# Performance work log

Measured on AMD Instinct MI355X. Metric: run time of the kernel, lower is better.

Reference implementation:

```python
"""Hybrid decoder layer (DEPTH layers, DEPTH=1 here), post-norm with DeepNorm residual scaling.

Per layer, with alpha = (2*DEPTH)**0.25:
  h <- LN1(alpha*h + 0.5*SwiGLU_1(h))          macaron first half-step channel mixer
  h <- LN2(alpha*h + Mix(h))                   parallel head-group token mixing
  h <- LN3(alpha*h + 0.5*SwiGLU_2(h))          macaron second half-step channel mixer
Mix(h): one combined input projection h @ w_in whose columns are partitioned into
  * RWKV-7 head group (20 heads x 64): r, k, v, and low-rank decay / in-context-rate / gate inputs,
    per-channel token shift, data-dependent decay, generalized delta-rule state scan,
    per-head group norm, r*k bonus, output gate;
  * dilated sliding-window attention group (12 heads x 64): q, k, v with partial rotary
    (first 16 of 64 dims, theta 5e5); every head evaluates three causal dilation branches
    (window, dilation) = (128,1), (512,4), (2048,16), keys gathered by stride, and the branch
    outputs are mixed with weights proportional to their softmax denominators;
  group outputs are concatenated (1280 + 768 = 2048) into one output projection w_out.
Inputs: x (BATCH, SEQ, D_MODEL) f32, positions (BATCH, SEQ) int32, per-layer parameters stacked
on a leading DEPTH axis. Output: (BATCH, SEQ, D_MODEL).
"""
import jax, jax.numpy as jnp
from jax import lax

D_MODEL = 2048
BATCH = 2
SEQ = 8192
DEPTH = 1

HEAD_DIM = 64
N_MIX_HEADS = D_MODEL // HEAD_DIM
ATTN_HEADS = 12
RWKV_HEADS = N_MIX_HEADS - ATTN_HEADS
ATTN_DIM = ATTN_HEADS * HEAD_DIM
RWKV_DIM = RWKV_HEADS * HEAD_DIM
DECAY_LORA = 96
ICLR_LORA = 96
GATE_LORA = 256
PROJ_DIM = 3 * RWKV_DIM + DECAY_LORA + ICLR_LORA + GATE_LORA + 3 * ATTN_DIM
DILATION_PAIRS = ((128, 1), (512, 4), (2048, 16))
ATTN_BLOCK = 128
ROPE_THETA = 500000.0
ROT_DIM = HEAD_DIM // 4
D_FF = 5632
ALPHA = (2 * DEPTH) ** 0.25
BETA = (8 * DEPTH) ** -0.25
LN_EPS = 1e-5
GN_EPS = 64e-5


def _layer_norm(x, g, b):
    xf = x.astype(jnp.float32)
    mu = jnp.mean(xf, -1, keepdims=True)
    xc = xf - mu
    var = jnp.mean(xc * xc, -1, keepdims=True)
    return (xc * lax.rsqrt(var + LN_EPS) * g + b).astype(x.dtype)


def _swiglu(x, w_gate, w_up, w_down):
    return (jax.nn.silu(x @ w_gate) * (x @ w_up)) @ w_down


def _token_shift(z, mu):
    prev = jnp.pad(z, ((0, 0), (1, 0), (0, 0)))[:, :-1]
    return z + (prev - z) * mu


def _partial_rope(x, positions):
    half = ROT_DIM // 2
    inv_freq = jnp.power(ROPE_THETA, -jnp.arange(half, dtype=jnp.float32) * (2.0 / ROT_DIM))
    ang = positions.astype(jnp.float32)[:, :, None, None] * inv_freq
    cos, sin = jnp.cos(ang), jnp.sin(ang)
    x1, x2, rest = x[..., :half], x[..., half:ROT_DIM], x[..., ROT_DIM:]
    return jnp.concatenate([x1 * cos - x2 * sin, x2 * cos + x1 * sin, rest], -1)


def _wkv7_scan(r, w, k, v, a, b):
    B_, T_, H_, N_ = r.shape

    def step(S, inp):
        r_t, w_t, k_t, v_t, a_t, b_t = inp
        S = (S * w_t[:, :, None, :]
             + jnp.einsum('bhij,bhj->bhi', S, a_t)[..., None] * b_t[:, :, None, :]
             + v_t[..., :, None] * k_t[..., None, :])
        return S, jnp.einsum('bhij,bhj->bhi', S, r_t)

    S0 = jnp.zeros((B_, H_, N_, N_), jnp.float32)
    xs = tuple(jnp.moveaxis(t, 1, 0) for t in (r, w, k, v, a, b))
    _, y = lax.scan(step, S0, xs)
    return jnp.moveaxis(y, 0, 1)


def _rwkv7_mix(r, k, v, w_lo, a_lo, g_lo, mu_r, mu_k, mu_v, mu_w, mu_a, mu_g,
               w0, w2, a0, a2, g2, k_k, k_a, r_k, gn_g, gn_b):
    f32 = jnp.float32
    B_, T_, _ = r.shape
    r = _token_shift(r, mu_r.astype(f32))
    k = _token_shift(k, mu_k.astype(f32))
    v = _token_shift(v, mu_v.astype(f32))
    w_lo = _token_shift(w_lo, mu_w.astype(f32))
    a_lo = _token_shift(a_lo, mu_a.astype(f32))
    g_lo = _token_shift(g_lo, mu_g.astype(f32))
    w = -jax.nn.softplus(-(w0.astype(f32) + jnp.tanh(w_lo) @ w2.astype(f32))) - 0.5
    decay = jnp.exp(-jnp.exp(w))
    a = jax.nn.sigmoid(a0.astype(f32) + a_lo @ a2.astype(f32))
    g = jax.nn.sigmoid(g_lo) @ g2.astype(f32)

    def heads(t):
        return t.reshape(B_, T_, RWKV_HEADS, HEAD_DIM)

    kk = heads(k * k_k.astype(f32))
    kk = kk / jnp.maximum(jnp.sqrt(jnp.sum(kk * kk, -1, keepdims=True)), 1e-12)
    k = k * (1.0 + (a - 1.0) * k_a.astype(f32))
    rh, kh, vh, ah = heads(r), heads(k), heads(v), heads(a)
    y = _wkv7_scan(rh, heads(decay), kh, vh, -kk, kk * ah)
    mu = jnp.mean(y, -1, keepdims=True)
    yc = y - mu
    var = jnp.mean(yc * yc, -1, keepdims=True)
    yn = (yc * lax.rsqrt(var + GN_EPS)).reshape(B_, T_, RWKV_DIM) * gn_g.astype(f32) + gn_b.astype(f32)
    bonus = jnp.sum(rh * kh * r_k.astype(f32), -1, keepdims=True) * vh
    return (yn + bonus.reshape(B_, T_, RWKV_DIM)) * g


def _dilated_branch(q, k, v, window, dilation):
    B_, H_, S_, E_ = q.shape
    span = window // dilation
    unit = dilation * ATTN_BLOCK
    Sp = -(-S_ // unit) * unit
    L = Sp // dilation
    nb = L // ATTN_BLOCK
    pad = ((0, 0), (0, 0), (0, Sp - S_), (0, 0))

    def to_blocks(t):
        t = jnp.pad(t, pad).reshape(B_, H_, L, dilation, E_)
        return jnp.swapaxes(t, 2, 3).reshape(B_, H_, dilation, nb, ATTN_BLOCK, E_)

    def with_prev(t):
        prev = jnp.concatenate([jnp.zeros_like(t[:, :, :, :1]), t[:, :, :, :-1]], axis=3)
        return jnp.concatenate([prev, t], axis=4)

    qb = to_blocks(q)
    kw = with_prev(to_blocks(k))
    vw = with_prev(to_blocks(v))
    s = jnp.einsum('bhrnqe,bhrnke->bhrnqk', qb, kw) * (E_ ** -0.5)
    qi = jnp.arange(ATTN_BLOCK)[:, None] + ATTN_BLOCK
    kj = jnp.arange(2 * ATTN_BLOCK)[None, :]
    rel = qi - kj
    band = (rel >= 0) & (rel <= span)
    valid = band[None] & ((jnp.arange(nb)[:, None, None] > 0) | (kj[None] >= ATTN_BLOCK))
    s = jnp.where(valid, s, -jnp.inf)
    m = jnp.max(s, -1, keepdims=True)
    p = jnp.exp(s - m)
    den = jnp.sum(p, -1, keepdims=True)
    o = jnp.einsum('bhrnqk,bhrnke->bhrnqe', p, vw) / den
    lse = (m + jnp.log(den))[..., 0]
    o = jnp.swapaxes(o.reshape(B_, H_, dilation, L, E_), 2, 3).reshape(B_, H_, Sp, E_)[:, :, :S_]
    lse = jnp.swapaxes(lse.reshape(B_, H_, dilation, L), 2, 3).reshape(B_, H_, Sp)[:, :, :S_]
    return o, lse


def _dilated_attention(q, k, v, positions):
    B_, T_, _ = q.shape

    def heads(t):
        return t.reshape(B_, T_, ATTN_HEADS, HEAD_DIM)

    q = jnp.swapaxes(_partial_rope(heads(q), positions), 1, 2)
    k = jnp.swapaxes(_partial_rope(heads(k), positions), 1, 2)
    v = jnp.swapaxes(heads(v), 1, 2)
    outs, lses = zip(*[_dilated_branch(q, k, v, w, d) for (w, d) in DILATION_PAIRS])
    wts = jax.nn.softmax(jnp.stack(lses), axis=0)
    o = jnp.einsum('gbht,gbhte->bthe', wts, jnp.stack(outs))
    return o.reshape(B_, T_, ATTN_DIM)


def _hybrid_mixer(h, positions, w_in, mu_r, mu_k, mu_v, mu_w, mu_a, mu_g, w0, w2, a0, a2, g2,
                  k_k, k_a, r_k, gn_g, gn_b, w_out):
    proj = (h @ w_in).astype(jnp.float32)
    widths = (RWKV_DIM, RWKV_DIM, RWKV_DIM, DECAY_LORA, ICLR_LORA, GATE_LORA, ATTN_DIM, ATTN_DIM, ATTN_DIM)
    cuts = [sum(widths[:i + 1]) for i in range(len(widths) - 1)]
    r, k, v, w_lo, a_lo, g_lo, qa, ka, va = jnp.split(proj, cuts, axis=-1)
    y_rwkv = _rwkv7_mix(r, k, v, w_lo, a_lo, g_lo, mu_r, mu_k, mu_v, mu_w, mu_a, mu_g,
                        w0, w2, a0, a2, g2, k_k, k_a, r_k, gn_g, gn_b)
    y_attn = _dilated_attention(qa, ka, va, positions)
    y = jnp.concatenate([y_rwkv, y_attn], -1).astype(h.dtype)
    return y @ w_out


def setup_inputs(seed: int = 0) -> dict:
    key = jax.random.key(seed)
    keys = jax.random.split(key, 32)
    counter = iter(range(32))
    f32 = jnp.float32

    def nk():
        return keys[next(counter)]

    def normal(shape, scale):
        return jax.random.normal(nk(), shape, f32) * scale

    def unif(shape, lo, hi):
        return jax.random.uniform(nk(), shape, f32, lo, hi)

    Ld = DEPTH
    x = normal((BATCH, SEQ, D_MODEL), 1.0)
    offsets = jax.random.randint(nk(), (BATCH, 1), 0, 1024)
    positions = (offsets + jnp.arange(SEQ)[None, :]).astype(jnp.int32)
    return {
        "x": x,
        "positions": positions,
        "ffn1_w_gate": normal((Ld, D_MODEL, D_FF), D_MODEL ** -0.5),
        "ffn1_w_up": normal((Ld, D_MODEL, D_FF), D_MODEL ** -0.5),
        "ffn1_w_down": normal((Ld, D_FF, D_MODEL), BETA * D_FF ** -0.5),
        "ln1_g": 1.0 + normal((Ld, D_MODEL), 0.02),
        "ln1_b": normal((Ld, D_MODEL), 0.02),
        "w_in": normal((Ld, D_MODEL, PROJ_DIM), D_MODEL ** -0.5),
        "mu_r": unif((Ld, RWKV_DIM), 0.0, 1.0),
        "mu_k": unif((Ld, RWKV_DIM), 0.0, 1.0),
        "mu_v": unif((Ld, RWKV_DIM), 0.0, 1.0),
        "mu_w": unif((Ld, DECAY_LORA), 0.0, 1.0),
        "mu_a": unif((Ld, ICLR_LORA), 0.0, 1.0),
        "mu_g": unif((Ld, GATE_LORA), 0.0, 1.0),
        "w0": unif((Ld, RWKV_DIM), -6.5, -1.5),
        "w2": normal((Ld, DECAY_LORA, RWKV_DIM), 0.5 * DECAY_LORA ** -0.5),
        "a0": normal((Ld, RWKV_DIM), 0.1),
        "a2": normal((Ld, ICLR_LORA, RWKV_DIM), ICLR_LORA ** -0.5),
        "g2": normal((Ld, GATE_LORA, RWKV_DIM), GATE_LORA ** -0.5),
        "k_k": 0.85 + normal((Ld, RWKV_DIM), 0.05),
        "k_a": 1.0 + normal((Ld, RWKV_DIM), 0.05),
        "r_k": normal((Ld, RWKV_HEADS, HEAD_DIM), 0.1),
        "gn_g": 1.0 + normal((Ld, RWKV_DIM), 0.02),
        "gn_b": normal((Ld, RWKV_DIM), 0.02),
        "w_out": normal((Ld, D_MODEL, D_MODEL), BETA * D_MODEL ** -0.5),
        "ln2_g": 1.0 + normal((Ld, D_MODEL), 0.02),
        "ln2_b": normal((Ld, D_MODEL), 0.02),
        "ffn2_w_gate": normal((Ld, D_MODEL, D_FF), D_MODEL ** -0.5),
        "ffn2_w_up": normal((Ld, D_MODEL, D_FF), D_MODEL ** -0.5),
        "ffn2_w_down": normal((Ld, D_FF, D_MODEL), BETA * D_FF ** -0.5),
        "ln3_g": 1.0 + normal((Ld, D_MODEL), 0.02),
        "ln3_b": normal((Ld, D_MODEL), 0.02),
    }


def reference(x, positions, ffn1_w_gate, ffn1_w_up, ffn1_w_down, ln1_g, ln1_b, w_in,
              mu_r, mu_k, mu_v, mu_w, mu_a, mu_g, w0, w2, a0, a2, g2, k_k, k_a, r_k,
              gn_g, gn_b, w_out, ln2_g, ln2_b, ffn2_w_gate, ffn2_w_up, ffn2_w_down, ln3_g, ln3_b):
    h = x
    for l in range(DEPTH):
        h = _layer_norm(ALPHA * h + 0.5 * _swiglu(h, ffn1_w_gate[l], ffn1_w_up[l], ffn1_w_down[l]),
                        ln1_g[l], ln1_b[l])
        mix = _hybrid_mixer(h, positions, w_in[l], mu_r[l], mu_k[l], mu_v[l], mu_w[l], mu_a[l], mu_g[l],
                            w0[l], w2[l], a0[l], a2[l], g2[l], k_k[l], k_a[l], r_k[l],
                            gn_g[l], gn_b[l], w_out[l])
        h = _layer_norm(ALPHA * h + mix, ln2_g[l], ln2_b[l])
        h = _layer_norm(ALPHA * h + 0.5 * _swiglu(h, ffn2_w_gate[l], ffn2_w_up[l], ffn2_w_down[l]),
                        ln3_g[l], ln3_b[l])
    return h
```

## Files before the change

kernel.hip:

```cpp
#include <hip/hip_runtime.h>
#include <hip/hip_cooperative_groups.h>
#include <cstdio>
namespace cg = cooperative_groups;

#ifndef N_LAUNCH_MODE
#define N_LAUNCH_MODE 1
#endif

#define LAS __attribute__((address_space(3)))
typedef unsigned short bf16_t;
typedef short bf16x8 __attribute__((ext_vector_type(8)));
typedef float f32x4 __attribute__((ext_vector_type(4)));
typedef float f32x2 __attribute__((ext_vector_type(2)));
typedef unsigned u32x4 __attribute__((ext_vector_type(4)));
typedef unsigned u32x2 __attribute__((ext_vector_type(2)));

constexpr int T_ = 8192, B_ = 2, M_ = B_ * T_, D_ = 2048, FF_ = 5632;
constexpr int RW_ = 1280, NHR_ = 20, NHA_ = 12, AD_ = 768;
constexpr int NIN_ = 6656;
constexpr float ALPHA_ = 1.189207115002721f;
constexpr float LN_EPS_ = 1e-5f, GN_EPS_ = 64e-5f;
constexpr int NPHASE = 15;
constexpr int LDS_BYTES = 131072;

constexpr size_t MiB = 1048576ull;
constexpr size_t WS_HF = 0;
constexpr size_t WS_WIN = 128 * MiB;
constexpr size_t WS_WOUT = 154 * MiB;
constexpr size_t WS_WLORA = 290 * MiB + 262144;
constexpr size_t WS_WGU = 164 * MiB;
constexpr size_t WS_WD = 208 * MiB;
constexpr size_t WS_XB = 230 * MiB;
constexpr size_t WS_H = 294 * MiB;
constexpr size_t WS_PRKV = 294 * MiB;
constexpr size_t WS_PLORA = 438 * MiB;
constexpr size_t WS_PV = 470 * MiB;
constexpr size_t WS_XLORA = 414 * MiB;
constexpr size_t WS_LW = 164 * MiB;
constexpr size_t WS_LA = 204 * MiB;
constexpr size_t WS_LG = 164 * MiB;
constexpr size_t WS_Y = 248 * MiB;
constexpr size_t WS_LSE = 288 * MiB;
constexpr size_t WS_O = 438 * MiB;
constexpr size_t WS_Z2 = 294 * MiB;
constexpr size_t DO_PQ = 0, DO_PK = 24 * MiB, DO_VT = 48 * MiB, DO_YY = 0;

struct Params {
    const float* in[32];
    float* out;
    unsigned char* ws;
    int ph_lo, ph_hi;
};

__device__ __forceinline__ bf16_t f2bf(float f) { unsigned u = __float_as_uint(f); u += 0x7FFFu + ((u >> 16) & 1u); return (bf16_t)(u >> 16); }
__device__ __forceinline__ float bf2f(bf16_t b) { return __uint_as_float(((unsigned)b) << 16); }
__device__ __forceinline__ unsigned cvt_pk_bf16(float lo, float hi) { unsigned r; asm("v_cvt_pk_bf16_f32 %0, %1, %2" : "=v"(r) : "v"(lo), "v"(hi)); return r; }
__device__ __forceinline__ float bflo(unsigned w) { return __uint_as_float(w << 16); }
__device__ __forceinline__ float bfhi(unsigned w) { return __uint_as_float(w & 0xffff0000u); }
template <int CTRL> __device__ __forceinline__ float dppf(float x) { return __builtin_bit_cast(float, __builtin_amdgcn_update_dpp(0, __builtin_bit_cast(int, x), CTRL, 0xf, 0xf, false)); }
__device__ __forceinline__ int tidx() { int t = threadIdx.x; asm volatile("" : "+v"(t)); return t; }
__device__ __forceinline__ float red16(float x) {
    x += dppf<0xB1>(x); x += dppf<0x4E>(x); x += dppf<0x141>(x); x += dppf<0x128>(x); return x;
}
__device__ __forceinline__ float wave_sum(float x) {
#pragma unroll
    for (int o = 32; o >= 1; o >>= 1) x += __shfl_xor(x, o);
    return x;
}

namespace pg8 {
constexpr int BM = 256, BK = 64, HALF = 128, HTB = HALF * BK * 2, STAGE_BYTES = 8 * HTB, NXCD = 8, WGM = 8;
__device__ __forceinline__ int lds_byte(int r, int c) { const int st = (r >> 4) * 2 + (c >> 5), rr = r & 15, cc = c & 31, ob = rr * 64 + cc * 2; return st * 1024 + (ob ^ (((ob >> 9) & 1) << 5)); }
__device__ __forceinline__ void stage_rc(int b, int& R, int& C) { const int st = b / 1024, sb = b % 1024, swz = sb ^ (((sb >> 9) & 1) << 5); R = (st >> 1) * 16 + swz / 64; C = (st & 1) * 32 + (swz % 64) / 2; }
__device__ __forceinline__ int perm32(int rho) { const int n = rho >> 4, i = rho & 15; return 8 * (i >> 2) + 4 * n + (i & 3); }
struct Unit { int pm, pn; };
struct Gemm { const bf16_t* A; const bf16_t* Bt; int M, N, K, lda, ldb; };
struct StaticOrder {
    int nM, nN, nwg, G, c;
    __device__ void init(int M, int N, int G_, int c_) { nM = M / BM; nN = N / BM; nwg = nM * nN; G = G_; c = c_; }
    __device__ bool next(int i, Unit& u) const {
        const long L = (long)i * G + c; if (L >= nwg) return false;
        int wgid = (int)L; { const int q = nwg / NXCD, r = nwg % NXCD, xcd = wgid % NXCD, off = wgid / NXCD; wgid = (xcd < r ? xcd * (q + 1) : r * (q + 1) + (xcd - r) * q) + off; }
        const int nig = WGM * nN, gid = wgid / nig, fm = gid * WGM, gsz = (nM - fm) < WGM ? (nM - fm) : WGM;
        u.pm = fm + ((wgid % nig) % gsz); u.pn = (wgid % nig) / gsz; return true;
    }
};

template <class Epi>
__device__ __forceinline__ void gemm_phase(LAS unsigned char* lds, const Gemm g, const StaticOrder& S, const Epi& E) {
    const int tid = tidx(), wid = __builtin_amdgcn_readfirstlane(tid >> 6), lane = tid & 63, wr = wid >> 2, wc = wid & 3, fr = lane & 15, fq = lane >> 4;
    int K = g.K, lda_ = g.lda, ldb_ = g.ldb; asm volatile("" : "+s"(K), "+s"(lda_), "+s"(ldb_));
    const int nt = K / BK;
    unsigned voffA[2], voffB[2];
#pragma unroll
    for (int i = 0; i < 2; ++i) { int R, C; stage_rc(tid * 16 + i * 8192, R, C); const int Rb = Epi::PERM ? ((R & ~31) + perm32(R & 31)) : R;
        voffA[i] = (unsigned)(R * lda_ + C) * 2u; voffB[i] = (unsigned)(Rb * ldb_ + C) * 2u; }
    const size_t kstep = (size_t)(BK * 2);
    const size_t hstepA = (size_t)HALF * lda_ * 2, hstepB = (size_t)HALF * ldb_ * 2;
    const size_t tstepA = 2 * hstepA, tstepB = 2 * hstepB;
    const unsigned ldsw = (unsigned)wid * 1024u;
    const int aoff = lds_byte(wr * 64 + fr, fq * 8), boff = lds_byte(wc * 32 + fr, fq * 8);
#define PG8_SA(b, h) (((b) * 2 + (h)) * HTB)
#define PG8_SB(b, h) ((4 + (b) * 2 + (h)) * HTB)
#define PG8_STAGE(bufoff, gbase, voff) do { _Pragma("unroll") for (int _i = 0; _i < 2; ++_i) \
        __builtin_amdgcn_global_load_lds((const unsigned*)((const char*)(gbase) + (voff)[_i]), (LAS unsigned*)(lds + (bufoff) + ldsw + _i * 8192), 16, 0, 0); } while (0)
// ... 142 lines not shown
        } else {
            size_t boff; int ldc, colt; bool inws = true;
            if (u.pn < 15) { boff = WS_PRKV; ldc = 3840; colt = u.pn * 256; }
            else { const int t = (u.pn - 17) / 3; inws = (t == 2); boff = (t == 0) ? DO_PQ : (t == 1 ? DO_PK : WS_PV); ldc = 768; colt = ((u.pn - 17) % 3) * 256; }
            bf16_t* base = (bf16_t*)(ws + (long)boff + (inws ? 0l : delta));
#pragma unroll
            for (int ai = 0; ai < 2; ++ai)
#pragma unroll
                for (int m = 0; m < 4; ++m) {
                    bf16_t* rowp = base + (size_t)(row0 + ai * 128 + m * 16) * ldc + colt + cl;
#pragma unroll
                    for (int bj = 0; bj < 2; ++bj) {
                        const f32x4 v0 = acc[ai][bj][m][0], v1 = acc[ai][bj][m][1];
                        u32x4 w; w.x = cvt_pk_bf16(v0[0], v0[1]); w.y = cvt_pk_bf16(v0[2], v0[3]); w.z = cvt_pk_bf16(v1[0], v1[1]); w.w = cvt_pk_bf16(v1[2], v1[3]);
                        *(u32x4*)(rowp + bj * 128) = w;
                    }
                }
        }
    }
};
__device__ __forceinline__ int map_row(int n, int mode) {
    if (mode == 1) return (n >> 7) * 256 + (n & 127);
    if (mode == 2) return (n >> 7) * 256 + 128 + (n & 127);
    if (mode == 3) return n < 4288 ? n : n + 64;
    return n;
}
__device__ void convert_weight(const float* __restrict__ W, int K, int N, bf16_t* __restrict__ Wt, int ldk, int mode, float* tile, int bid, int G) {
    const int tid = tidx(), kr = tid >> 4, nc = (tid & 15) * 4, kp = tid & 31, nr = tid >> 5;
    const int tn_n = N / 64, tn_k = K / 64, ntile = tn_n * tn_k;
    int t = bid; if (t >= ntile) return;
    f32x4 v0, v1;
    { const int tk = t / tn_n, tn = t % tn_n; const float* src = W + (size_t)(tk * 64 + kr) * N + tn * 64 + nc; v0 = *(const f32x4*)src; v1 = *(const f32x4*)(src + (size_t)32 * N); }
    while (t < ntile) {
        const int tk = t / tn_n, tn = t % tn_n, tnext = t + G;
        const f32x4 c0 = v0, c1 = v1;
        if (tnext < ntile) { const int tk2 = tnext / tn_n, tn2 = tnext % tn_n; const float* src = W + (size_t)(tk2 * 64 + kr) * N + tn2 * 64 + nc; v0 = *(const f32x4*)src; v1 = *(const f32x4*)(src + (size_t)32 * N); }
#pragma unroll
        for (int j = 0; j < 4; ++j) { tile[kr * 65 + nc + j] = c0[j]; tile[(32 + kr) * 65 + nc + j] = c1[j]; }
        __syncthreads();
        const int drow0 = map_row(tn * 64, mode);
#pragma unroll
        for (int i = 0; i < 4; ++i) { const int n = nr + 16 * i; const float a = tile[(2 * kp) * 65 + n], bq = tile[(2 * kp + 1) * 65 + n];
            *(unsigned*)(Wt + (size_t)(drow0 + n) * ldk + tk * 64 + 2 * kp) = cvt_pk_bf16(a, bq); }
        __syncthreads();
        t = tnext;
    }
}
__device__ void convert_ffn_weights(const Params& p, int ig, int iu, int idn, float* tile, int bid, int G) {
    bf16_t* Wgu = (bf16_t*)(p.ws + WS_WGU); bf16_t* Wd = (bf16_t*)(p.ws + WS_WD);
    convert_weight(p.in[ig], D_, FF_, Wgu, D_, 1, tile, bid, G);
    convert_weight(p.in[iu], D_, FF_, Wgu, D_, 2, tile, (bid + 85) % G, G);
    convert_weight(p.in[idn], FF_, D_, Wd, FF_, 0, tile, (bid + 170) % G, G);
}

__device__ void ln_phase(const float* __restrict__ Z, const float* __restrict__ gam, const float* __restrict__ bet, float* outf, bf16_t* outb, int bid, int G) {
    const int tid = tidx(), wave = tid >> 6, lane = tid & 63;
    f32x4 gv[8], bv[8];
#pragma unroll
    for (int i = 0; i < 8; ++i) { gv[i] = *(const f32x4*)(gam + i * 256 + lane * 4); bv[i] = *(const f32x4*)(bet + i * 256 + lane * 4); }
    for (int row = bid * 8 + wave; row < M_; row += G * 8) {
        const float* zr = Z + (size_t)row * D_;
        f32x4 x[8]; float s = 0.f;
#pragma unroll
        for (int i = 0; i < 8; ++i) { x[i] = *(const f32x4*)(zr + i * 256 + lane * 4); s += (x[i][0] + x[i][1]) + (x[i][2] + x[i][3]); }
        s = wave_sum(s); const float mean = s * (1.0f / D_);
        float q = 0.f;
#pragma unroll
        for (int i = 0; i < 8; ++i) { x[i] = x[i] - mean; q += (x[i][0] * x[i][0] + x[i][1] * x[i][1]) + (x[i][2] * x[i][2] + x[i][3] * x[i][3]); }
        q = wave_sum(q); const float rstd = 1.0f / sqrtf(q * (1.0f / D_) + LN_EPS_);
#pragma unroll
        for (int i = 0; i < 8; ++i) {
            const f32x4 o = x[i] * rstd * gv[i] + bv[i];
            if (outf) *(f32x4*)(outf + (size_t)row * D_ + i * 256 + lane * 4) = o;
            if (outb) { u32x2 w; w.x = cvt_pk_bf16(o[0], o[1]); w.y = cvt_pk_bf16(o[2], o[3]); *(u32x2*)(outb + (size_t)row * D_ + i * 256 + lane * 4) = w; }
        }
    }
}

__device__ void phase_convert0(const Params& p, unsigned char* lds, int bid, int G) {
    float* tile = (float*)lds;
    const int tid = tidx();
    convert_ffn_weights(p, 2, 3, 4, tile, bid, G);
    convert_weight(p.in[7], D_, 6592, (bf16_t*)(p.ws + WS_WIN), D_, 3, tile, bid, G);
    convert_weight(p.in[24], D_, D_, (bf16_t*)(p.ws + WS_WOUT), D_, 0, tile, (bid + 128) % G, G);
    { unsigned* z = (unsigned*)((bf16_t*)(p.ws + WS_WIN) + (size_t)4288 * D_); for (int i = bid * 512 + tid; i < 64 * D_ / 2; i += G * 512) z[i] = 0u; }
    { const f32x4* x4 = (const f32x4*)p.in[0]; u32x2* o = (u32x2*)(p.ws + WS_XB);
      for (int i = bid * 512 + tid; i < M_ * D_ / 4; i += G * 512) { const f32x4 v = x4[i]; u32x2 w; w.x = cvt_pk_bf16(v[0], v[1]); w.y = cvt_pk_bf16(v[2], v[3]); o[i] = w; } }
}

__device__ void phase_prep(const Params& p, unsigned char* lds, int bid, int G) {
    const int tid = tidx();
    {
        bf16_t* WL = (bf16_t*)(p.ws + WS_WLORA);
        const float* s0 = p.in[15]; const float* s1 = p.in[17]; const float* s2 = p.in[18];
        for (int i = bid * 512 + tid; i < 1280 * 256; i += G * 512) {
            const int n = i >> 8, k = i & 255;
            WL[i] = (k < 96) ? f2bf(s0[(size_t)k * 1280 + n]) : (bf16_t)0;
            WL[1280 * 256 + i] = (k < 96) ? f2bf(s1[(size_t)k * 1280 + n]) : (bf16_t)0;
            WL[2 * 1280 * 256 + i] = f2bf(s2[(size_t)k * 1280 + n]);
        }
    }
    {
        const float* PL = (const float*)(p.ws + WS_PLORA); bf16_t* XL = (bf16_t*)(p.ws + WS_XLORA);
        const float* mu_w = p.in[11]; const float* mu_a = p.in[12]; const float* mu_g = p.in[13];
        for (int i = bid * 512 + tid; i < M_ * 768; i += G * 512) {
            const int t = i / 768, c = i % 768; float o = 0.f;
            int src = -1; float mu = 0.f; int kind = 0;
            if (c < 96) { src = c; mu = mu_w[c]; kind = 0; }
            else if (c >= 256 && c < 352) { src = 96 + (c - 256); mu = mu_a[c - 256]; kind = 1; }
            else if (c >= 512) { src = 192 + (c - 512); mu = mu_g[c - 512]; kind = 2; }
            if (src >= 0) {
                const float z = PL[(size_t)t * 512 + src]; const float zp = (t % T_) ? PL[(size_t)(t - 1) * 512 + src] : 0.f;
                const float s = z + (zp - z) * mu;
                o = (kind == 0) ? tanhf(s) : (kind == 1 ? s : 1.0f / (1.0f + expf(-s)));
            }
            XL[i] = f2bf(o);
        }
    }
    {
        bf16_t* Pq = (bf16_t*)((unsigned char*)p.out + DO_PQ); bf16_t* Pk = (bf16_t*)((unsigned char*)p.out + DO_PK);
        const int* pos = (const int*)p.in[1];
        for (int i = bid * 512 + tid; i < M_ * 2 * NHA_ * 8; i += G * 512) {
            const int j = i & 7, hh = (i >> 3) % NHA_, qk = (i / (8 * NHA_)) & 1, t = i / (16 * NHA_);
            bf16_t* P = (qk ? Pk : Pq) + (size_t)t * AD_ + hh * 64;
            const float invf = exp2f(-(float)j * 2.3664460711655217f);
            const float ang = (float)pos[t] * invf; const double rv = (double)ang * 0.15915494309189535; const float rev = (float)(rv - rint(rv));
            const float sn = __builtin_amdgcn_sinf(rev), cs = __builtin_amdgcn_cosf(rev);
            const float x1 = bf2f(P[j]), x2 = bf2f(P[8 + j]);
            P[j] = f2bf(x1 * cs - x2 * sn); P[8 + j] = f2bf(x2 * cs + x1 * sn);
        }
    }
    {
        const bf16_t* Pv = (const bf16_t*)(p.ws + WS_PV); bf16_t* VT = (bf16_t*)((unsigned char*)p.out + DO_VT);
        bf16_t* tl = (bf16_t*)lds;
        for (int job = bid; job < (M_ / 256) * NHA_; job += G) {
            const int hh = job % NHA_, tb = job / NHA_, tok0 = tb * 256, b = tok0 / T_, t0 = tok0 % T_;
            __syncthreads();
            for (int i = tid; i < 256 * 32; i += 512) { const int tr = i >> 5, cp = i & 31; *(unsigned*)(tl + tr * 66 + cp * 2) = *(const unsigned*)(Pv + (size_t)(tok0 + tr) * AD_ + hh * 64 + cp * 2); }
            __syncthreads();
#pragma unroll
            for (int g = 0; g < 3; ++g) {
                const int sh = 2 * g, d = 1 << sh, per = 256 >> sh;
                bf16_t* dst = VT + (size_t)g * M_ * AD_ + ((size_t)(b * NHA_ + hh) * 64) * T_;
                for (int o = tid; o < 64 * 256; o += 512) {
                    const int e = o >> 8, j = o & 255, r = j / per, q = j % per, tloc = q * d + r;
                    dst[(size_t)e * T_ + r * (T_ >> sh) + (t0 >> sh) + q] = tl[tloc * 66 + e];
                }
            }
        }
        __syncthreads();
    }
}

__device__ __forceinline__ float lora_act(int which, float x, float c) {
    if (which == 0) { const float z = -(c + x); const float sp = fmaxf(z, 0.f) + __logf(1.0f + __expf(-fabsf(z))); return __expf(-sp - 0.5f); }
    if (which == 1) return __builtin_amdgcn_rcpf(1.0f + __expf(-(c + x)));
    return x;
}
__device__ void lora_phase(const Params& p, unsigned char* lds, int wlo, int whi, int bid, int G) {
    const int tid = tidx(), wave = tid >> 6, lane = tid & 63, rl = lane & 15, gq = lane >> 4;
    const bf16_t* XL = (const bf16_t*)(p.ws + WS_XLORA); const bf16_t* WL = (const bf16_t*)(p.ws + WS_WLORA);
    unsigned char* Ash = lds;
    unsigned char* Bsh = lds + 128 * 528;
    asm volatile("" : "+s"(wlo), "+s"(whi));
    const int nw = whi - wlo, nitem = 128 * nw * 2;
    for (int item = bid; item < nitem; item += G) {
        const int half = item & 1, which = wlo + (item >> 1) % nw, rb = (item >> 1) / nw;
// ... 130 lines not shown
    for (int i = 0; i < 4; ++i) {
        const int chunk = tid + 512 * i, e = chunk >> 5, part = chunk & 31, k0 = part * 8;
        u32x4 val = {0u, 0u, 0u, 0u};
        if (n > 0 || k0 >= 128) val = *(const u32x4*)(VT + (size_t)e * T_ + r * L + 128 * (n - 1) + k0);
        *(u32x4*)(Vsh + e * 528 + part * 16) = val;
    }
    const int q = 16 * wave + qn; const size_t qtok = (size_t)b * T_ + (size_t)(128 * n + q) * d + r;
    const bf16x8 Q0 = *(const bf16x8*)(Pq + qtok * AD_ + hh * 64 + gq * 8), Q1 = *(const bf16x8*)(Pq + qtok * AD_ + hh * 64 + 32 + gq * 8);
    __syncthreads();
    const int s0 = wave >> 1;
    f32x4 sacc[5][2];
#pragma unroll
    for (int st = 0; st < 5; ++st)
#pragma unroll
        for (int bb = 0; bb < 2; ++bb) {
            const int row = (s0 + st) * 32 + bb * 16 + qn;
            const bf16x8 K0 = *(const bf16x8*)(Ksh + row * 144 + gq * 16), K1 = *(const bf16x8*)(Ksh + row * 144 + 64 + gq * 16);
            f32x4 a = {0.f, 0.f, 0.f, 0.f};
            a = __builtin_amdgcn_mfma_f32_16x16x32_bf16(K0, Q0, a, 0, 0, 0);
            a = __builtin_amdgcn_mfma_f32_16x16x32_bf16(K1, Q1, a, 0, 0, 0);
            sacc[st][bb] = a;
        }
    const float SC = 0.125f * 1.4426950408889634f;
    float mx = -INFINITY;
#pragma unroll
    for (int st = 0; st < 5; ++st)
#pragma unroll
        for (int bb = 0; bb < 2; ++bb)
#pragma unroll
            for (int i = 0; i < 4; ++i) {
                const int kap = 32 * (s0 + st) + 8 * gq + 4 * bb + i, rel = q + 128 - kap;
                const bool valid = (rel >= 0) && (rel <= 128) && (n > 0 || kap >= 128);
                const float sv = valid ? sacc[st][bb][i] * SC : -INFINITY;
                sacc[st][bb][i] = sv; mx = fmaxf(mx, sv);
            }
    mx = fmaxf(mx, __shfl_xor(mx, 16)); mx = fmaxf(mx, __shfl_xor(mx, 32));
    float den = 0.f; bf16x8 Pf[5];
#pragma unroll
    for (int st = 0; st < 5; ++st) {
        float pv[8];
#pragma unroll
        for (int bb = 0; bb < 2; ++bb)
#pragma unroll
            for (int i = 0; i < 4; ++i) { const float pe = __builtin_amdgcn_exp2f(sacc[st][bb][i] - mx); pv[bb * 4 + i] = pe; den += pe; }
        u32x4 w; w.x = cvt_pk_bf16(pv[0], pv[1]); w.y = cvt_pk_bf16(pv[2], pv[3]); w.z = cvt_pk_bf16(pv[4], pv[5]); w.w = cvt_pk_bf16(pv[6], pv[7]);
        Pf[st] = __builtin_bit_cast(bf16x8, w);
    }
    den += __shfl_xor(den, 16); den += __shfl_xor(den, 32);
    f32x4 oacc[4];
#pragma unroll
    for (int et = 0; et < 4; ++et) oacc[et] = (f32x4){0.f, 0.f, 0.f, 0.f};
#pragma unroll
    for (int st = 0; st < 5; ++st)
#pragma unroll
        for (int et = 0; et < 4; ++et) {
            const bf16x8 Vf = *(const bf16x8*)(Vsh + (16 * et + qn) * 528 + ((s0 + st) * 32 + 8 * gq) * 2);
            oacc[et] = __builtin_amdgcn_mfma_f32_16x16x32_bf16(Vf, Pf[st], oacc[et], 0, 0, 0);
        }
    const float inv = 1.0f / den;
#pragma unroll
    for (int et = 0; et < 4; ++et) {
        u32x2 w; w.x = cvt_pk_bf16(oacc[et][0] * inv, oacc[et][1] * inv); w.y = cvt_pk_bf16(oacc[et][2] * inv, oacc[et][3] * inv);
        *(u32x2*)(Og + qtok * AD_ + hh * 64 + 16 * et + 4 * gq) = w;
    }
    if (gq == 0) lse[qtok * NHA_ + hh] = mx * 0.6931471805599453f + logf(den);
}

__device__ void phase_scan_attn(const Params& p, unsigned char* lds, int bid, int G) {
    constexpr int NSCAN = 160, NITEM = 3 * 1536;
    if (G > NSCAN) {
        if (bid < NSCAN) { const int xcd = bid & 7, slot = bid >> 3; scan_unit(p, lds, xcd * 5 + (slot >> 2), slot & 3); }
        else { for (int it = bid - NSCAN; it < NITEM; it += G - NSCAN) attn_item(p, lds, it); }
    } else {
        for (int u = bid; u < NSCAN; u += G) scan_unit(p, lds, u >> 2, u & 3);
        for (int it = bid; it < NITEM; it += G) attn_item(p, lds, it);
    }
    __syncthreads();
}

__device__ void phase_post(const Params& p, int bid, int G) {
    const int tid = tidx(), wave = tid >> 6, lane = tid & 63, cgp = lane & 15;
    const bf16_t* Prkv = (const bf16_t*)(p.ws + WS_PRKV); const bf16_t* La = (const bf16_t*)(p.ws + WS_LA); const bf16_t* Lg = (const bf16_t*)(p.ws + WS_LG);
    const bf16_t* Ys = (const bf16_t*)(p.ws + WS_Y); bf16_t* YY = (bf16_t*)((unsigned char*)p.out + DO_YY);
    for (int task = bid * 8 + wave; task < M_ * 5; task += G * 8) {
        const int t = task / 5, hg = task % 5, ch = hg * 256 + lane * 4; const int tseq = t % T_;
        const bf16_t* pr = Prkv + (size_t)t * 3840 + ch;
        const u32x2 rr = *(const u32x2*)pr, kr_ = *(const u32x2*)(pr + 1280), vr = *(const u32x2*)(pr + 2560);
        u32x2 rp = {0u, 0u}, kp = rp, vp = rp;
        if (tseq > 0) { rp = *(const u32x2*)(pr - 3840); kp = *(const u32x2*)(pr - 3840 + 1280); vp = *(const u32x2*)(pr - 3840 + 2560); }
        const u32x2 a2 = *(const u32x2*)(La + (size_t)t * 1280 + ch), g2 = *(const u32x2*)(Lg + (size_t)t * 1280 + ch), y2 = *(const u32x2*)(Ys + (size_t)t * 1280 + ch);
        const f32x4 r0 = {bflo(rr.x), bfhi(rr.x), bflo(rr.y), bfhi(rr.y)}, r1 = {bflo(rp.x), bfhi(rp.x), bflo(rp.y), bfhi(rp.y)};
        const f32x4 k0 = {bflo(kr_.x), bfhi(kr_.x), bflo(kr_.y), bfhi(kr_.y)}, k1 = {bflo(kp.x), bfhi(kp.x), bflo(kp.y), bfhi(kp.y)};
        const f32x4 v0 = {bflo(vr.x), bfhi(vr.x), bflo(vr.y), bfhi(vr.y)}, v1 = {bflo(vp.x), bfhi(vp.x), bflo(vp.y), bfhi(vp.y)};
        const f32x4 av = {bflo(a2.x), bfhi(a2.x), bflo(a2.y), bfhi(a2.y)}, gv = {bflo(g2.x), bfhi(g2.x), bflo(g2.y), bfhi(g2.y)}, yv = {bflo(y2.x), bfhi(y2.x), bflo(y2.y), bfhi(y2.y)};
        const f32x4 mu_r = *(const f32x4*)(p.in[8] + ch), mu_k = *(const f32x4*)(p.in[9] + ch), mu_v = *(const f32x4*)(p.in[10] + ch);
        const f32x4 k_a = *(const f32x4*)(p.in[20] + ch), r_k = *(const f32x4*)(p.in[21] + ch), gng = *(const f32x4*)(p.in[22] + ch), gnb = *(const f32x4*)(p.in[23] + ch);
        const f32x4 r = r0 + (r1 - r0) * mu_r, k = k0 + (k1 - k0) * mu_k, v = v0 + (v1 - v0) * mu_v;
        const f32x4 k2 = k * (1.0f + (av - 1.0f) * k_a);
        const f32x4 rk4 = r * k2 * r_k;
        float rk = red16((rk4[0] + rk4[1]) + (rk4[2] + rk4[3]));
        float mu = red16((yv[0] + yv[1]) + (yv[2] + yv[3])) * (1.0f / 64.0f);
        const f32x4 yc = yv - mu;
        float var = red16((yc[0] * yc[0] + yc[1] * yc[1]) + (yc[2] * yc[2] + yc[3] * yc[3])) * (1.0f / 64.0f);
        const float rstd = 1.0f / sqrtf(var + GN_EPS_);
        const f32x4 o = (yc * rstd * gng + gnb + v * rk) * gv;
        u32x2 w; w.x = cvt_pk_bf16(o[0], o[1]); w.y = cvt_pk_bf16(o[2], o[3]);
        *(u32x2*)(YY + (size_t)t * D_ + ch) = w;
    }
    const bf16_t* Og = (const bf16_t*)(p.ws + WS_O); const float* lse = (const float*)(p.ws + WS_LSE);
    for (int task = bid * 8 + wave; task < M_ * 3; task += G * 8) {
        const int t = task / 3, hg = task % 3, hh = hg * 4 + (lane >> 4), c = hh * 64 + cgp * 4;
        const float l0 = lse[(size_t)t * NHA_ + hh], l1 = lse[(size_t)M_ * NHA_ + (size_t)t * NHA_ + hh], l2 = lse[(size_t)2 * M_ * NHA_ + (size_t)t * NHA_ + hh];
        const float lm = fmaxf(l0, fmaxf(l1, l2)); const float e0 = __expf(l0 - lm), e1 = __expf(l1 - lm), e2 = __expf(l2 - lm); const float inv = 1.0f / (e0 + e1 + e2);
        const u32x2 o0 = *(const u32x2*)(Og + (size_t)t * AD_ + c), o1 = *(const u32x2*)(Og + (size_t)M_ * AD_ + (size_t)t * AD_ + c), o2 = *(const u32x2*)(Og + (size_t)2 * M_ * AD_ + (size_t)t * AD_ + c);
        const f32x4 a0 = {bflo(o0.x), bfhi(o0.x), bflo(o0.y), bfhi(o0.y)}, a1 = {bflo(o1.x), bfhi(o1.x), bflo(o1.y), bfhi(o1.y)}, a2 = {bflo(o2.x), bfhi(o2.x), bflo(o2.y), bfhi(o2.y)};
        const f32x4 o = (a0 * e0 + a1 * e1 + a2 * e2) * inv;
        u32x2 w; w.x = cvt_pk_bf16(o[0], o[1]); w.y = cvt_pk_bf16(o[2], o[3]);
        *(u32x2*)(YY + (size_t)t * D_ + RW_ + c) = w;
    }
}

__global__ void __launch_bounds__(512, 2) fwd_kernel(Params p) {
    extern __shared__ __attribute__((aligned(16))) unsigned char lds_raw[];
    cg::grid_group grid = cg::this_grid();
    LAS unsigned char* ldsl = (LAS unsigned char*)lds_raw;
    const int bid = blockIdx.x, G = gridDim.x;
    unsigned char* ws = p.ws;
    const int lo = p.ph_lo, hi = p.ph_hi;
#define IN(k) (lo <= (k) && (k) < hi)
#define GSYNC() do { grid.sync(); } while (0)
#define SEAM(k) do { if (IN(k) && IN((k) + 1)) GSYNC(); } while (0)
    bf16_t* Xb = (bf16_t*)(ws + WS_XB); bf16_t* Hh = (bf16_t*)(ws + WS_H); float* Hf = (float*)(ws + WS_HF);
    bf16_t* Wgu = (bf16_t*)(ws + WS_WGU); bf16_t* Wd = (bf16_t*)(ws + WS_WD);

    if (IN(0)) { phase_convert0(p, lds_raw, bid, G); } SEAM(0);
    if (IN(1)) { pg8::Gemm g{Xb, Wgu, M_, 2 * FF_, D_, D_, D_}; pg8::StaticOrder S; S.init(M_, 2 * FF_, G, bid); EpiSwiGLU E{Hh, FF_}; pg8::gemm_phase(ldsl, g, S, E); } SEAM(1);
    if (IN(2)) { pg8::Gemm g{Hh, Wd, M_, D_, FF_, FF_, FF_}; pg8::StaticOrder S; S.init(M_, D_, G, bid); EpiRes E{p.out, p.in[0], D_, ALPHA_, 0.5f}; pg8::gemm_phase(ldsl, g, S, E); } SEAM(2);
    if (IN(3)) { ln_phase(p.out, p.in[5], p.in[6], Hf, Xb, bid, G); } SEAM(3);
    if (IN(4)) {
        pg8::Gemm g{Xb, (bf16_t*)(ws + WS_WIN), M_, NIN_, D_, D_, D_}; pg8::StaticOrder S; S.init(M_, NIN_, G, bid);
        EpiWin E{ws, (long)((unsigned char*)p.out - ws)};
        pg8::gemm_phase(ldsl, g, S, E);
    } SEAM(4);
    if (IN(5)) { phase_prep(p, lds_raw, bid, G); } SEAM(5);
    if (IN(6)) { lora_phase(p, lds_raw, 0, 2, bid, G); } SEAM(6);
    if (IN(7)) { phase_scan_attn(p, lds_raw, bid, G); } SEAM(7);
    if (IN(8)) { lora_phase(p, lds_raw, 2, 3, bid, G); } SEAM(8);
    if (IN(9)) { phase_post(p, bid, G); } SEAM(9);
    if (IN(10)) { pg8::Gemm g{(bf16_t*)((unsigned char*)p.out + DO_YY), (bf16_t*)(ws + WS_WOUT), M_, D_, D_, D_, D_}; pg8::StaticOrder S; S.init(M_, D_, G, bid); EpiRes E{(float*)(ws + WS_Z2), Hf, D_, ALPHA_, 1.0f}; pg8::gemm_phase(ldsl, g, S, E); } SEAM(10);
    if (IN(11)) { ln_phase((const float*)(ws + WS_Z2), p.in[25], p.in[26], Hf, Xb, bid, G); convert_ffn_weights(p, 27, 28, 29, (float*)lds_raw, bid, G); } SEAM(11);
    if (IN(12)) { pg8::Gemm g{Xb, Wgu, M_, 2 * FF_, D_, D_, D_}; pg8::StaticOrder S; S.init(M_, 2 * FF_, G, bid); EpiSwiGLU E{Hh, FF_}; pg8::gemm_phase(ldsl, g, S, E); } SEAM(12);
    if (IN(13)) { pg8::Gemm g{Hh, Wd, M_, D_, FF_, FF_, FF_}; pg8::StaticOrder S; S.init(M_, D_, G, bid); EpiRes E{p.out, Hf, D_, ALPHA_, 0.5f}; pg8::gemm_phase(ldsl, g, S, E); } SEAM(13);
    if (IN(14)) { ln_phase(p.out, p.in[30], p.in[31], p.out, nullptr, bid, G); }
#undef IN
#undef SEAM
}

extern "C" void kernel_launch(void* const* d_in, const int* in_sizes, int n_in, void* d_out, int out_size, void* d_ws, size_t ws_size, hipStream_t stream) {
    static int grid_blocks = 0;
    if (grid_blocks == 0) {
        int dev = 0, cus = 0, per_cu = 0;
        hipGetDevice(&dev);
        hipDeviceGetAttribute(&cus, hipDeviceAttributeMultiprocessorCount, dev);
        if (hipFuncSetAttribute((const void*)fwd_kernel, hipFuncAttributeMaxDynamicSharedMemorySize, LDS_BYTES) != hipSuccess) { fprintf(stderr, "hipFuncSetAttribute failed\n"); }
        if (hipOccupancyMaxActiveBlocksPerMultiprocessor(&per_cu, (const void*)fwd_kernel, 512, LDS_BYTES) != hipSuccess || per_cu < 1) { fprintf(stderr, "occupancy query: %d\n", per_cu); per_cu = 1; }
        (void)hipGetLastError();
        grid_blocks = cus * 1;
        if (ws_size < 512 * MiB || n_in != 32) fprintf(stderr, "kernel_launch: unexpected ws_size %zu / n_in %d\n", ws_size, n_in);
    }
    Params p{};
    for (int i = 0; i < 32; ++i) p.in[i] = (const float*)d_in[i];
    p.out = (float*)d_out; p.ws = (unsigned char*)d_ws;
#if N_LAUNCH_MODE == 1
    p.ph_lo = 0; p.ph_hi = NPHASE;
    void* args[] = {&p};
    hipError_t e = hipLaunchCooperativeKernel((const void*)fwd_kernel, dim3(grid_blocks), dim3(512), args, LDS_BYTES, stream);
    if (e != hipSuccess) fprintf(stderr, "cooperative launch failed: %s (grid %d)\n", hipGetErrorString(e), grid_blocks);
#else
    for (int ph = 0; ph < NPHASE; ++ph) {
        p.ph_lo = ph; p.ph_hi = ph + 1;
        void* args[] = {&p};
        hipError_t e = hipLaunchCooperativeKernel((const void*)fwd_kernel, dim3(grid_blocks), dim3(512), args, LDS_BYTES, stream);
        if (e != hipSuccess) { fprintf(stderr, "launch %d failed: %s (grid %d)\n", ph, hipGetErrorString(e), grid_blocks); break; }
    }
#endif
}
```

Baseline: 4.213 ms.

## Pad mixer-output row stride and give post-phase waves fixed head groups with two-row unrolling

The concatenated mixer output YY and the converted w_out weight now use a padded row stride (2048+128) in place of 2048, and the output-projection GEMM reads them with that stride. The idea is to avoid power-of-two stride conflicts in channel or LDS access. The RWKV post-processing loop now pins each wave to one head group, so per-channel parameters are loaded once and stay in registers. Each wave also processes two token rows per iteration, issuing both rows' loads before computing, to raise memory-level parallelism. The costs are higher register pressure and a larger YY buffer footprint that must fit the existing output scratch region.

After: 4.192 ms. No clear change (-0.5%).

```diff
diff --git a/kernel.hip b/kernel.hip
--- a/kernel.hip
+++ b/kernel.hip
@@ -21,6 +21,7 @@
 constexpr float ALPHA_ = 1.189207115002721f;
 constexpr float LN_EPS_ = 1e-5f, GN_EPS_ = 64e-5f;
 constexpr int NPHASE = 15;
+constexpr int LDY_ = 2048 + 128;
 constexpr int LDS_BYTES = 131072;
 
 constexpr size_t MiB = 1048576ull;
@@ -329,7 +330,7 @@
     const int tid = tidx();
     convert_ffn_weights(p, 2, 3, 4, tile, bid, G);
     convert_weight(p.in[7], D_, 6592, (bf16_t*)(p.ws + WS_WIN), D_, 3, tile, bid, G);
-    convert_weight(p.in[24], D_, D_, (bf16_t*)(p.ws + WS_WOUT), D_, 0, tile, (bid + 128) % G, G);
+    convert_weight(p.in[24], D_, D_, (bf16_t*)(p.ws + WS_WOUT), LDY_, 0, tile, (bid + 128) % G, G);
     { unsigned* z = (unsigned*)((bf16_t*)(p.ws + WS_WIN) + (size_t)4288 * D_); for (int i = bid * 512 + tid; i < 64 * D_ / 2; i += G * 512) z[i] = 0u; }
     { const f32x4* x4 = (const f32x4*)p.in[0]; u32x2* o = (u32x2*)(p.ws + WS_XB);
       for (int i = bid * 512 + tid; i < M_ * D_ / 4; i += G * 512) { const f32x4 v = x4[i]; u32x2 w; w.x = cvt_pk_bf16(v[0], v[1]); w.y = cvt_pk_bf16(v[2], v[3]); o[i] = w; } }
@@ -626,30 +627,35 @@
     const int tid = tidx(), wave = tid >> 6, lane = tid & 63, cgp = lane & 15;
     const bf16_t* Prkv = (const bf16_t*)(p.ws + WS_PRKV); const bf16_t* La = (const bf16_t*)(p.ws + WS_LA); const bf16_t* Lg = (const bf16_t*)(p.ws + WS_LG);
     const bf16_t* Ys = (const bf16_t*)(p.ws + WS_Y); bf16_t* YY = (bf16_t*)((unsigned char*)p.out + DO_YY);
-    for (int task = bid * 8 + wave; task < M_ * 5; task += G * 8) {
-        const int t = task / 5, hg = task % 5, ch = hg * 256 + lane * 4; const int tseq = t % T_;
-        const bf16_t* pr = Prkv + (size_t)t * 3840 + ch;
-        const u32x2 rr = *(const u32x2*)pr, kr_ = *(const u32x2*)(pr + 1280), vr = *(const u32x2*)(pr + 2560);
-        u32x2 rp = {0u, 0u}, kp = rp, vp = rp;
-        if (tseq > 0) { rp = *(const u32x2*)(pr - 3840); kp = *(const u32x2*)(pr - 3840 + 1280); vp = *(const u32x2*)(pr - 3840 + 2560); }
-        const u32x2 a2 = *(const u32x2*)(La + (size_t)t * 1280 + ch), g2 = *(const u32x2*)(Lg + (size_t)t * 1280 + ch), y2 = *(const u32x2*)(Ys + (size_t)t * 1280 + ch);
-        const f32x4 r0 = {bflo(rr.x), bfhi(rr.x), bflo(rr.y), bfhi(rr.y)}, r1 = {bflo(rp.x), bfhi(rp.x), bflo(rp.y), bfhi(rp.y)};
-        const f32x4 k0 = {bflo(kr_.x), bfhi(kr_.x), bflo(kr_.y), bfhi(kr_.y)}, k1 = {bflo(kp.x), bfhi(kp.x), bflo(kp.y), bfhi(kp.y)};
-        const f32x4 v0 = {bflo(vr.x), bfhi(vr.x), bflo(vr.y), bfhi(vr.y)}, v1 = {bflo(vp.x), bfhi(vp.x), bflo(vp.y), bfhi(vp.y)};
-        const f32x4 av = {bflo(a2.x), bfhi(a2.x), bflo(a2.y), bfhi(a2.y)}, gv = {bflo(g2.x), bfhi(g2.x), bflo(g2.y), bfhi(g2.y)}, yv = {bflo(y2.x), bfhi(y2.x), bflo(y2.y), bfhi(y2.y)};
-        const f32x4 mu_r = *(const f32x4*)(p.in[8] + ch), mu_k = *(const f32x4*)(p.in[9] + ch), mu_v = *(const f32x4*)(p.in[10] + ch);
-        const f32x4 k_a = *(const f32x4*)(p.in[20] + ch), r_k = *(const f32x4*)(p.in[21] + ch), gng = *(const f32x4*)(p.in[22] + ch), gnb = *(const f32x4*)(p.in[23] + ch);
-        const f32x4 r = r0 + (r1 - r0) * mu_r, k = k0 + (k1 - k0) * mu_k, v = v0 + (v1 - v0) * mu_v;
-        const f32x4 k2 = k * (1.0f + (av - 1.0f) * k_a);
-        const f32x4 rk4 = r * k2 * r_k;
-        float rk = red16((rk4[0] + rk4[1]) + (rk4[2] + rk4[3]));
-        float mu = red16((yv[0] + yv[1]) + (yv[2] + yv[3])) * (1.0f / 64.0f);
-        const f32x4 yc = yv - mu;
-        float var = red16((yc[0] * yc[0] + yc[1] * yc[1]) + (yc[2] * yc[2] + yc[3] * yc[3])) * (1.0f / 64.0f);
-        const float rstd = 1.0f / sqrtf(var + GN_EPS_);
-        const f32x4 o = (yc * rstd * gng + gnb + v * rk) * gv;
-        u32x2 w; w.x = cvt_pk_bf16(o[0], o[1]); w.y = cvt_pk_bf16(o[2], o[3]);
-        *(u32x2*)(YY + (size_t)t * D_ + ch) = w;
+    {
+        const int gw = bid * 8 + wave, nslot = (G * 8) / 5;
+        if (gw < nslot * 5) {
+            const int hg = gw % 5, ch = hg * 256 + lane * 4;
+            const f32x4 mu_r = *(const f32x4*)(p.in[8] + ch), mu_k = *(const f32x4*)(p.in[9] + ch), mu_v = *(const f32x4*)(p.in[10] + ch);
+            const f32x4 k_a = *(const f32x4*)(p.in[20] + ch), r_k = *(const f32x4*)(p.in[21] + ch), gng = *(const f32x4*)(p.in[22] + ch), gnb = *(const f32x4*)(p.in[23] + ch);
+#define PO_LOAD(t, S) u32x2 S##rr, S##kr, S##vr, S##rp = {0u, 0u}, S##kp = {0u, 0u}, S##vp = {0u, 0u}, S##a2, S##g2, S##y2; { const bf16_t* pr = Prkv + (size_t)(t) * 3840 + ch; \
+                S##rr = *(const u32x2*)pr; S##kr = *(const u32x2*)(pr + 1280); S##vr = *(const u32x2*)(pr + 2560); \
+                if (((t) % T_) > 0) { S##rp = *(const u32x2*)(pr - 3840); S##kp = *(const u32x2*)(pr - 3840 + 1280); S##vp = *(const u32x2*)(pr - 3840 + 2560); } \
+                S##a2 = *(const u32x2*)(La + (size_t)(t) * 1280 + ch); S##g2 = *(const u32x2*)(Lg + (size_t)(t) * 1280 + ch); S##y2 = *(const u32x2*)(Ys + (size_t)(t) * 1280 + ch); }
+#define PO_UNP(w) ((f32x4){bflo(w.x), bfhi(w.x), bflo(w.y), bfhi(w.y)})
+#define PO_COMP(t, S) { const f32x4 r0 = PO_UNP(S##rr), r1 = PO_UNP(S##rp), k0 = PO_UNP(S##kr), k1 = PO_UNP(S##kp), v0 = PO_UNP(S##vr), v1 = PO_UNP(S##vp), av = PO_UNP(S##a2), gv = PO_UNP(S##g2), yv = PO_UNP(S##y2); \
+                const f32x4 r = r0 + (r1 - r0) * mu_r, k = k0 + (k1 - k0) * mu_k, v = v0 + (v1 - v0) * mu_v; \
+                const f32x4 k2 = k * (1.0f + (av - 1.0f) * k_a); const f32x4 rk4 = r * k2 * r_k; \
+                const float rk = red16((rk4[0] + rk4[1]) + (rk4[2] + rk4[3])); \
+                const float mu = red16((yv[0] + yv[1]) + (yv[2] + yv[3])) * (1.0f / 64.0f); const f32x4 yc = yv - mu; \
+                const float var = red16((yc[0] * yc[0] + yc[1] * yc[1]) + (yc[2] * yc[2] + yc[3] * yc[3])) * (1.0f / 64.0f); \
+                const float rstd = 1.0f / sqrtf(var + GN_EPS_); const f32x4 o = (yc * rstd * gng + gnb + v * rk) * gv; \
+                u32x2 w; w.x = cvt_pk_bf16(o[0], o[1]); w.y = cvt_pk_bf16(o[2], o[3]); *(u32x2*)(YY + (size_t)(t) * LDY_ + ch) = w; }
+            for (int t = gw / 5; t < M_; t += 2 * nslot) {
+                const int tb = t + nslot; const bool hasb = tb < M_; const int tbc = hasb ? tb : t;
+                PO_LOAD(t, A_); PO_LOAD(tbc, B_);
+                PO_COMP(t, A_);
+                if (hasb) PO_COMP(tb, B_);
+            }
+#undef PO_LOAD
+#undef PO_UNP
+#undef PO_COMP
+        }
     }
     const bf16_t* Og = (const bf16_t*)(p.ws + WS_O); const float* lse = (const float*)(p.ws + WS_LSE);
     for (int task = bid * 8 + wave; task < M_ * 3; task += G * 8) {
@@ -660,7 +666,7 @@
         const f32x4 a0 = {bflo(o0.x), bfhi(o0.x), bflo(o0.y), bfhi(o0.y)}, a1 = {bflo(o1.x), bfhi(o1.x), bflo(o1.y), bfhi(o1.y)}, a2 = {bflo(o2.x), bfhi(o2.x), bflo(o2.y), bfhi(o2.y)};
         const f32x4 o = (a0 * e0 + a1 * e1 + a2 * e2) * inv;
         u32x2 w; w.x = cvt_pk_bf16(o[0], o[1]); w.y = cvt_pk_bf16(o[2], o[3]);
-        *(u32x2*)(YY + (size_t)t * D_ + RW_ + c) = w;
+        *(u32x2*)(YY + (size_t)t * LDY_ + RW_ + c) = w;
     }
 }
 
@@ -691,7 +697,7 @@
     if (IN(7)) { phase_scan_attn(p, lds_raw, bid, G); } SEAM(7);
     if (IN(8)) { lora_phase(p, lds_raw, 2, 3, bid, G); } SEAM(8);
     if (IN(9)) { phase_post(p, bid, G); } SEAM(9);
-    if (IN(10)) { pg8::Gemm g{(bf16_t*)((unsigned char*)p.out + DO_YY), (bf16_t*)(ws + WS_WOUT), M_, D_, D_, D_, D_}; pg8::StaticOrder S; S.init(M_, D_, G, bid); EpiRes E{(float*)(ws + WS_Z2), Hf, D_, ALPHA_, 1.0f}; pg8::gemm_phase(ldsl, g, S, E); } SEAM(10);
+    if (IN(10)) { pg8::Gemm g{(bf16_t*)((unsigned char*)p.out + DO_YY), (bf16_t*)(ws + WS_WOUT), M_, D_, D_, LDY_, LDY_}; pg8::StaticOrder S; S.init(M_, D_, G, bid); EpiRes E{(float*)(ws + WS_Z2), Hf, D_, ALPHA_, 1.0f}; pg8::gemm_phase(ldsl, g, S, E); } SEAM(10);
     if (IN(11)) { ln_phase((const float*)(ws + WS_Z2), p.in[25], p.in[26], Hf, Xb, bid, G); convert_ffn_weights(p, 27, 28, 29, (float*)lds_raw, bid, G); } SEAM(11);
     if (IN(12)) { pg8::Gemm g{Xb, Wgu, M_, 2 * FF_, D_, D_, D_}; pg8::StaticOrder S; S.init(M_, 2 * FF_, G, bid); EpiSwiGLU E{Hh, FF_}; pg8::gemm_phase(ldsl, g, S, E); } SEAM(12);
     if (IN(13)) { pg8::Gemm g{Hh, Wd, M_, D_, FF_, FF_, FF_}; pg8::StaticOrder S; S.init(M_, D_, G, bid); EpiRes E{p.out, Hf, D_, ALPHA_, 0.5f}; pg8::gemm_phase(ldsl, g, S, E); } SEAM(13);
```
